# Performance work log

Measured on AMD Instinct MI355X. Metric: run time of the kernel, lower is better.

## Reference

```python
import math, functools
import jax, jax.numpy as jnp
from jax import lax

D_MODEL = 1024
BATCH = 4
SEQ = 4096
DEPTH = 1
DEC_BATCH = 128
DEC_SEQ = 4
PAST_LEN = 2048

A_GROUPS = ((128, 1), (512, 4), (2048, 16))
A_HEADS_PER_GROUP = 4
A_HEADS = 12
A_HEAD_DIM = 128
A_WIDTH = A_HEADS * A_HEAD_DIM
A_OUT = A_HEADS_PER_GROUP * A_HEAD_DIM
A_BLOCK = 128
G_HEADS = 8
G_DK = 128
G_DV = 128
G_QK = G_HEADS * G_DK
G_V = G_HEADS * G_DV
G_CONV_CH = 2 * G_QK + G_V
G_CONV = 4
G_CHUNK = 64
N_BRANCH = 2
D_FF = 2816
NORM_EPS = 1e-6
IN_SIZES = (A_WIDTH, A_WIDTH, A_WIDTH, G_CONV_CH, G_V, G_HEADS, G_HEADS, N_BRANCH * D_MODEL)
IN_WIDTH = 3 * A_WIDTH + G_CONV_CH + G_V + 2 * G_HEADS + N_BRANCH * D_MODEL


def _rms(x, w):
    xf = x.astype(jnp.float32)
    y = xf * lax.rsqrt(jnp.mean(xf * xf, axis=-1, keepdims=True) + NORM_EPS)
    return (y * w.astype(jnp.float32)).astype(x.dtype)


def _swiglu(x, w_gu, w_down):
    gate, up = jnp.split(x @ w_gu, 2, axis=-1)
    return (jax.nn.silu(gate) * up) @ w_down


def _split_cols(u, sizes):
    idx, acc = [], 0
    for s in sizes[:-1]:
        acc += s
        idx.append(acc)
    return jnp.split(u, idx, axis=-1)


def _alibi_slopes():
    return jnp.exp2(-8.0 * jnp.arange(1, A_HEADS + 1, dtype=jnp.float32) / A_HEADS)


def _dilated_prompt(q, k, v, window, dil, slopes):
    B, T, H, E = q.shape
    n = T // dil
    nb = -(-n // A_BLOCK)
    npad = nb * A_BLOCK
    wsub = window // dil

    def to_sub(a):
        a = a.reshape(B, n, dil, H, E).transpose(0, 2, 1, 3, 4)
        return jnp.pad(a, ((0, 0), (0, 0), (A_BLOCK, npad - n), (0, 0), (0, 0)))

    def band(a):
        a = to_sub(a)
        prev = a[:, :, :npad].reshape(B, dil, nb, A_BLOCK, H, E)
        cur = a[:, :, A_BLOCK:].reshape(B, dil, nb, A_BLOCK, H, E)
        return jnp.concatenate([prev, cur], axis=3)

    qs = to_sub(q)[:, :, A_BLOCK:].reshape(B, dil, nb, A_BLOCK, H, E)
    kb, vb = band(k), band(v)
    s = jnp.einsum('brnqhe,brnkhe->brnhqk', qs, kb, preferred_element_type=jnp.float32) * (E ** -0.5)
    qi = jnp.arange(A_BLOCK)[:, None]
    kj = jnp.arange(2 * A_BLOCK)[None, :]
    delta = A_BLOCK + qi - kj
    kpos = jnp.arange(nb)[:, None, None] * A_BLOCK + kj[None] - A_BLOCK
    valid = (delta >= 0) & (delta <= wsub) & (kpos >= 0)
    bias = -slopes.astype(jnp.float32)[:, None, None] * (dil * delta).astype(jnp.float32)
    s = jnp.where(valid[:, None], s + bias, -jnp.inf)
    m = jnp.max(s, axis=-1, keepdims=True)
    p = jnp.exp(s - m)
    den = jnp.sum(p, axis=-1)
    o = jnp.einsum('brnhqk,brnkhe->brnqhe', p, vb.astype(jnp.float32)) / jnp.swapaxes(den, -1, -2)[..., None]
    lse = jnp.swapaxes(m[..., 0] + jnp.log(den), -1, -2)
    o = o.reshape(B, dil, npad, H, E)[:, :, :n].transpose(0, 2, 1, 3, 4).reshape(B, T, H, E)
    lse = lse.reshape(B, dil, npad, H)[:, :, :n].transpose(0, 2, 1, 3).reshape(B, T, H)
    return o, lse


def _dilated_sample(q, k, v, kv_buf, window, dil, slopes):
    Bd, S, H, E = q.shape
    wb = kv_buf.shape[1]
    kc = jnp.concatenate([kv_buf[:, :, 0].astype(k.dtype), k], axis=1)
    vc = jnp.concatenate([kv_buf[:, :, 1].astype(v.dtype), v], axis=1)
    j = jnp.arange(window // dil + 1)
    idx = wb + jnp.arange(S)[:, None] - dil * j[None, :]
    valid = idx >= 0
    idx = jnp.maximum(idx, 0)
    kg = kc[:, idx]
    vg = vc[:, idx]
    s = jnp.einsum('bshe,bsjhe->bhsj', q, kg, preferred_element_type=jnp.float32) * (E ** -0.5)
    s = jnp.where(valid, s - slopes.astype(jnp.float32)[:, None, None] * (dil * j).astype(jnp.float32), -jnp.inf)
    m = jnp.max(s, axis=-1, keepdims=True)
    p = jnp.exp(s - m)
    den = jnp.sum(p, axis=-1)
    o = jnp.einsum('bhsj,bsjhe->bshe', p, vg.astype(jnp.float32)) / jnp.swapaxes(den, 1, 2)[..., None]
    lse = jnp.swapaxes(m[..., 0] + jnp.log(den), 1, 2)
    return o, lse


def _merge_groups(outs, lses, dtype):
    o = jnp.stack(outs, axis=0)
    w = jax.nn.softmax(jnp.stack(lses, axis=0), axis=0)
    o = jnp.sum(w[..., None] * o, axis=0)
    B, T = o.shape[:2]
    return o.reshape(B, T, A_OUT).astype(dtype)


def _group_heads(gi):
    return slice(gi * A_HEADS_PER_GROUP, (gi + 1) * A_HEADS_PER_GROUP)


def _attn_prompt(q, k, v, slopes):
    T = q.shape[1]
    outs, lses, rows = [], [], []
    for gi, (win, dil) in enumerate(A_GROUPS):
        hs = _group_heads(gi)
        kg, vg = k[:, :, hs], v[:, :, hs]
        o, l = _dilated_prompt(q[:, :, hs], kg, vg, win, dil, slopes[hs])
        keep = min(win, T)
        rows.append(jnp.stack([kg[:, T - keep:], vg[:, T - keep:]], axis=2))
        outs.append(o)
        lses.append(l)
    return _merge_groups(outs, lses, q.dtype), rows


def _attn_sample(q, k, v, bufs, slopes):
    outs, lses, rows = [], [], []
    for gi, (win, dil) in enumerate(A_GROUPS):
        hs = _group_heads(gi)
        kg, vg = k[:, :, hs], v[:, :, hs]
        o, l = _dilated_sample(q[:, :, hs], kg, vg, bufs[gi], win, dil, slopes[hs])
        rows.append(jnp.stack([kg, vg], axis=2))
        outs.append(o)
        lses.append(l)
    return _merge_groups(outs, lses, q.dtype), rows


def _short_conv(u, buf, w):
    T = u.shape[1]
    full = jnp.concatenate([buf, u], axis=1)
    y = full[:, :T] * w[0]
    for j in range(1, G_CONV):
        y = y + full[:, j:j + T] * w[j]
    return y, full[:, T:]


def _l2norm(x):
    return x * lax.rsqrt(jnp.sum(x * x, axis=-1, keepdims=True) + NORM_EPS)


def _gated_delta_chunked(q, k, v, g, beta, s0):
    B, T, H, _ = q.shape
    C = min(G_CHUNK, T)
    nc = -(-T // C)
    pad = nc * C - T

    def chunks(a):
        a = jnp.pad(a, ((0, 0), (0, pad)) + ((0, 0),) * (a.ndim - 2))
        a = a.reshape((B, nc, C) + a.shape[2:])
        return jnp.moveaxis(a, (1, 3), (0, 2))

    qc, kc, vc, gc, bc = (chunks(a) for a in (q, k, v, g, beta))
    gc = jnp.cumsum(gc, axis=-1)
    incl = jnp.tril(jnp.ones((C, C), bool))
    strict = jnp.tril(jnp.ones((C, C), bool), -1)
    decay = jnp.exp(jnp.where(incl, gc[..., :, None] - gc[..., None, :], -jnp.inf))
    kb = kc * bc[..., None]
    a_low = jnp.where(strict, jnp.einsum('nbhik,nbhjk->nbhij', kb, kc) * decay, 0.0)
    t_mat = a_low + jnp.eye(C, dtype=a_low.dtype)
    solve = functools.partial(lax.linalg.triangular_solve, left_side=True, lower=True, unit_diagonal=True)
    u = solve(t_mat, vc * bc[..., None])
    w = solve(t_mat, kb * jnp.exp(gc)[..., None])
    qk = jnp.einsum('nbhik,nbhjk->nbhij', qc, kc) * decay
    qg = qc * jnp.exp(gc)[..., None]
    kd = kc * jnp.exp(gc[..., -1:] - gc)[..., None]
    g_end = jnp.exp(gc[..., -1])

    def step(s, xs):
        u_i, w_i, qk_i, qg_i, kd_i, ge_i = xs
        v_new = u_i - jnp.einsum('bhck,bhkv->bhcv', w_i, s)
        o_i = jnp.einsum('bhck,bhkv->bhcv', qg_i, s) + jnp.einsum('bhcj,bhjv->bhcv', qk_i, v_new)
        s = s * ge_i[..., None, None] + jnp.einsum('bhck,bhcv->bhkv', kd_i, v_new)
        return s, o_i

    s_end, o = lax.scan(step, s0, (u, w, qk, qg, kd, g_end))
    o = jnp.transpose(o, (1, 0, 3, 2, 4)).reshape(B, nc * C, H, -1)[:, :T]
    return o, s_end


def _gated_deltanet(qkv, z, b_logit, a_logit, conv_buf, s0, conv_w, a_log, dt_bias, norm_w):
    B, T, _ = qkv.shape
    y, conv_new = _short_conv(qkv, conv_buf.astype(qkv.dtype), conv_w)
    y = jax.nn.silu(y.astype(jnp.float32))
    q, k, v = jnp.split(y, [G_QK, 2 * G_QK], axis=-1)
    q = _l2norm(q.reshape(B, T, G_HEADS, G_DK)) * (G_DK ** -0.5)
    k = _l2norm(k.reshape(B, T, G_HEADS, G_DK))
    v = v.reshape(B, T, G_HEADS, G_DV)
    beta = jax.nn.sigmoid(b_logit.astype(jnp.float32))
    g = -jnp.exp(a_log.astype(jnp.float32)) * jax.nn.softplus(a_logit.astype(jnp.float32) + dt_bias.astype(jnp.float32))
    o, s_new = _gated_delta_chunked(q, k, v, g, beta, s0.astype(jnp.float32))
    o = o * lax.rsqrt(jnp.mean(o * o, axis=-1, keepdims=True) + NORM_EPS) * norm_w.astype(jnp.float32)
    o = o * jax.nn.silu(z.astype(jnp.float32).reshape(B, T, G_HEADS, G_DV))
    return o.reshape(B, T, G_V).astype(qkv.dtype), conv_new, s_new


def _layer(x, attn_a, conv_buf, s0, norm_ffn1, w_ffn1_gu, w_ffn1_down, norm_mix, w_in, conv_w,
           gdn_a_log, gdn_dt_bias, gdn_norm, w_proj_a, w_proj_b, w_out, norm_ffn2, w_ffn2_gu, w_ffn2_down):
    B, T, _ = x.shape
    x = x + 0.5 * _swiglu(_rms(x, norm_ffn1), w_ffn1_gu, w_ffn1_down)
    h = _rms(x, norm_mix)
    qa, ka, va, qkv_b, z_b, b_b, a_b, gate = _split_cols(h @ w_in, IN_SIZES)
    heads = lambda t: t.reshape(B, T, A_HEADS, A_HEAD_DIM)
    o_a, kv_rows = attn_a(heads(qa), heads(ka), heads(va))
    o_b, conv_new, s_new = _gated_deltanet(qkv_b, z_b, b_b, a_b, conv_buf, s0, conv_w,
                                           gdn_a_log, gdn_dt_bias, gdn_norm)
    gt = jax.nn.sigmoid(gate.astype(jnp.float32))
    merged = (gt[..., :D_MODEL] * (o_a @ w_proj_a).astype(jnp.float32)
              + gt[..., D_MODEL:] * (o_b @ w_proj_b).astype(jnp.float32))
    x = x + merged.astype(x.dtype) @ w_out
    x = x + 0.5 * _swiglu(_rms(x, norm_ffn2), w_ffn2_gu, w_ffn2_down)
    return x, kv_rows, conv_new, s_new


def setup_inputs(seed: int = 0) -> dict:
    key = jax.random.key(seed)
    ks = jax.random.split(key, 24)
    f32 = jnp.float32
    nrm = lambda k, shape, scale: jax.random.normal(k, shape, f32) * scale
    gain = lambda k, shape: 1.0 + 0.02 * jax.random.normal(k, shape, f32)
    wins = [min(w, PAST_LEN) for (w, _) in A_GROUPS]
    kv_shape = lambda wb: (DEPTH, DEC_BATCH, wb, 2, A_HEADS_PER_GROUP, A_HEAD_DIM)
    dt = jnp.exp(jax.random.uniform(ks[14], (DEPTH, G_HEADS), f32, math.log(1e-3), math.log(0.1)))
    return {
        'x_prompt': nrm(ks[0], (BATCH, SEQ, D_MODEL), 1.0),
        'x_sample': nrm(ks[1], (DEC_BATCH, DEC_SEQ, D_MODEL), 1.0),
        'cache_kv_w128': nrm(ks[2], kv_shape(wins[0]), 1.0),
        'cache_kv_w512': nrm(ks[3], kv_shape(wins[1]), 1.0),
        'cache_kv_w2048': nrm(ks[4], kv_shape(wins[2]), 1.0),
        'state_conv': nrm(ks[5], (DEPTH, DEC_BATCH, G_CONV - 1, G_CONV_CH), 1.0),
        'state_ssm': nrm(ks[6], (DEPTH, DEC_BATCH, G_HEADS, G_DK, G_DV), 0.1),
# ... rest of the reference not shown
```

## Files before the change

### kernel.hip

```cpp
#include <hip/hip_runtime.h>
#include <cstdio>
#include <cstdint>
#define MK_N_LAUNCHES 1
namespace pg8 {
#define PG8_LAS __attribute__((address_space(3)))
typedef unsigned short bf16_t;
typedef short bf16x8 __attribute__((ext_vector_type(8)));
typedef float f32x4 __attribute__((ext_vector_type(4)));
typedef unsigned u32x4 __attribute__((ext_vector_type(4)));
constexpr int BM = 256, BK = 64, HALF = 128, HTB = HALF * BK * 2  , STAGE_BYTES = 8 * HTB, NXCD = 8, WGM = 8;

__host__ __device__ __forceinline__ int lds_byte(int r, int c) { const int st = (r >> 4) * 2 + (c >> 5), rr = r & 15, cc = c & 31, ob = rr * 64 + cc * 2; return st * 1024 + (ob ^ (((ob >> 9) & 1) << 5)); }
__host__ __device__ __forceinline__ void stage_rc(int b, int& R, int& C) { const int st = b / 1024, sb = b % 1024, swz = sb ^ (((sb >> 9) & 1) << 5); R = (st >> 1) * 16 + swz / 64; C = (st & 1) * 32 + (swz % 64) / 2; }
__host__ __device__ __forceinline__ int perm32(int rho) { const int n = rho >> 4, i = rho & 15; return 8 * (i >> 2) + 4 * n + (i & 3); }

struct Unit { int pm, pn; };
struct Gemm { const bf16_t* A; const bf16_t* Bt; int M, N, K; };
struct StaticOrder {
    int nM, nN, nwg, G, c;
    __host__ __device__ void init(int M, int N, int G_, int c_) { nM = M / BM; nN = N / BM; nwg = nM * nN; G = G_; c = c_; }
    __host__ __device__ bool next(int i, Unit& u) const {
        const long L = (long)i * G + c; if (L >= nwg) return false;
        int wgid = (int)L; { const int q = nwg / NXCD, r = nwg % NXCD, xcd = wgid % NXCD, off = wgid / NXCD; wgid = (xcd < r ? xcd * (q + 1) : r * (q + 1) + (xcd - r) * q) + off; }
        const int nig = WGM * nN, gid = wgid / nig, fm = gid * WGM, gsz = (nM - fm) < WGM ? (nM - fm) : WGM;
// ... 400 lines not shown
    volatile LAS unsigned* MISC;
    gu32* ctl;
    int tid, lane, wave, G, bx;
    const float* const* in; float* out; unsigned char* ws;
};
#define IN_XP 0
#define IN_XS 1
#define IN_C128 2
#define IN_C512 3
#define IN_C2048 4
#define IN_SCONV 5
#define IN_SSSM 6
#define IN_NF1 7
#define IN_W1GU 8
#define IN_W1D 9
#define IN_NMIX 10
#define IN_WIN 11
#define IN_CONVW 12
#define IN_ALOG 13
#define IN_DTB 14
#define IN_GNORM 15
#define IN_WPA 16
#define IN_WPB 17
#define IN_WOUT 18
#define IN_NF2 19
#define IN_W2GU 20
#define IN_W2D 21
#define IN_NOUT 22

template <class Map>
__device__ __forceinline__ void p0_transpose_item(const float* W, int K, int N, bf16* WT, const float* gain, LAS float* scr, int item, int lane, Map map) {
    const int nblk = (N + 31) / 32, kb = item / nblk, nb = item % nblk, k0 = 64 * kb, n0 = 32 * nb;
    const int nc = n0 + (lane & 31); const bool okc = nc < N;
#pragma unroll 8
    for (int i = 0; i < 32; ++i) { const int kk = 2 * i + (lane >> 5); float v = okc ? W[(size_t)(k0 + kk) * N + nc] : 0.f; if (gain) v *= gain[k0 + kk]; scr[kk * 33 + (lane & 31)] = v; }
    LDS_WAIT(); asm volatile("" ::: "memory");
    const int c = lane & 7;
#pragma unroll
    for (int j = 0; j < 4; ++j) { const int n = (lane >> 3) + 8 * j; const LAS float* s = scr + (8 * c) * 33 + n;
        v4u o; o.x = pk2(s[0 * 33], s[1 * 33]); o.y = pk2(s[2 * 33], s[3 * 33]); o.z = pk2(s[4 * 33], s[5 * 33]); o.w = pk2(s[6 * 33], s[7 * 33]);
        if (n0 + n < N) *(GAS v4u*)(WT + (size_t)map(n0 + n) * K + k0 + 8 * c) = o; }
    LDS_WAIT(); asm volatile("" ::: "memory");
}
struct MapId { __device__ __forceinline__ int operator()(int c) const { return c; } };
struct MapGU { __device__ __forceinline__ int operator()(int c) const { return c < FF ? 256 * (c >> 7) + (c & 127) : 256 * ((c - FF) >> 7) + 128 + ((c - FF) & 127); } };
struct MapIn { __device__ __forceinline__ int operator()(int c) const { return c < 8704 ? c : (c < 8720 ? U_BA + (c - 8704) : c - 16); } };

__device__ __forceinline__ void p0_prologue(Frame& F) {
    LAS float* scr = (LAS float*)(F.ldv + RING_OFF + F.wave * 16384);
    const int gw = F.bx * NWAVES + F.wave, NGW = F.G * NWAVES;
    bf16* W1A = (bf16*)(F.ws + WS_W1A); bf16* W1B = (bf16*)(F.ws + WS_W1B); bf16* WIN = (bf16*)(F.ws + WS_WIN); bf16* WPA = (bf16*)(F.ws + WS_WPA);
    bf16* WPB = (bf16*)(F.ws + WS_WPB); bf16* WOUT = (bf16*)(F.ws + WS_WOUT); bf16* W2A = (bf16*)(F.ws + WS_W2A); bf16* W2B = (bf16*)(F.ws + WS_W2B);
    constexpr int I_GU = (D / 64) * (NGU / 32), I_DN = (FF / 64) * (D / 32), I_IN = (D / 64) * ((NIN + 31) / 32), I_PA = (512 / 64) * (D / 32), I_DD = (D / 64) * (D / 32);
    constexpr int NITEMS = 2 * I_GU + 2 * I_DN + I_IN + I_PA + 2 * I_DD;
    for (int it = gw; it < NITEMS; it += NGW) {
        int r = it;
        if (r < I_GU) { p0_transpose_item(F.in[IN_W1GU], D, NGU, W1A, F.in[IN_NF1], scr, r, F.lane, MapGU()); continue; } r -= I_GU;
        if (r < I_GU) { p0_transpose_item(F.in[IN_W2GU], D, NGU, W2A, F.in[IN_NF2], scr, r, F.lane, MapGU()); continue; } r -= I_GU;
        if (r < I_DN) { p0_transpose_item(F.in[IN_W1D], FF, D, W1B, nullptr, scr, r, F.lane, MapId()); continue; } r -= I_DN;
        if (r < I_DN) { p0_transpose_item(F.in[IN_W2D], FF, D, W2B, nullptr, scr, r, F.lane, MapId()); continue; } r -= I_DN;
        if (r < I_IN) { p0_transpose_item(F.in[IN_WIN], D, NIN, WIN, F.in[IN_NMIX], scr, r, F.lane, MapIn()); continue; } r -= I_IN;
        if (r < I_PA) { p0_transpose_item(F.in[IN_WPA], 512, D, WPA, nullptr, scr, r, F.lane, MapId()); continue; } r -= I_PA;
        if (r < I_DD) { p0_transpose_item(F.in[IN_WPB], D, D, WPB, nullptr, scr, r, F.lane, MapId()); continue; } r -= I_DD;
        p0_transpose_item(F.in[IN_WOUT], D, D, WOUT, nullptr, scr, r, F.lane, MapId());
    }
    { const int gt = F.bx * 512 + F.tid, NT = F.G * 512; GAS v4u* z = (GAS v4u*)(WIN + (size_t)NIN * D);
      for (int i = gt; i < (NINP - NIN) * D / 8; i += NT) z[i] = (v4u){0u, 0u, 0u, 0u}; }
    bf16* XB = (bf16*)(F.ws + WS_XB); float* RSTD1 = (float*)(F.ws + WS_RSTD1);
    for (int m = gw; m < MT; m += NGW) {
        const float* xrow = (m < MP) ? F.in[IN_XP] + (size_t)m * D : F.in[IN_XS] + (size_t)(m - MP) * D;
        const GAS f32x4* xr = (const GAS f32x4*)xrow + F.lane; f32x4 v[4]; float s = 0.f;
#pragma unroll
        for (int j = 0; j < 4; ++j) { v[j] = xr[64 * j]; s += (v[j].x * v[j].x + v[j].y * v[j].y) + (v[j].z * v[j].z + v[j].w * v[j].w); }
        s = wave_sum(s);
        GAS v2u* o8 = (GAS v2u*)(XB + (size_t)m * D) + F.lane;
#pragma unroll
        for (int j = 0; j < 4; ++j) { v2u w; w.x = pk2(v[j].x, v[j].y); w.y = pk2(v[j].z, v[j].w); o8[64 * j] = w; }
        if (F.lane == 0) RSTD1[m] = rsqrtf(s * (1.0f / D) + EPS);
    }
}

__device__ __forceinline__ void final_norm(Frame& F) {
    const int gw = F.bx * NWAVES + F.wave, NGW = F.G * NWAVES;
    const float* ssq = (const float*)(F.ctl + CW_SSQ4); const GAS f32x4* nw = (const GAS f32x4*)F.in[IN_NOUT] + F.lane;
    f32x4 g[4];
#pragma unroll
    for (int j = 0; j < 4; ++j) g[j] = nw[64 * j];
    for (int m = gw; m < MT; m += NGW) {
        const float r = rsqrtf(ssq[m] * (1.0f / D) + EPS);
        GAS f32x4* xr = (GAS f32x4*)(F.out + O_Y + (size_t)m * D) + F.lane;
#pragma unroll
        for (int j = 0; j < 4; ++j) { f32x4 v = xr[64 * j]; xr[64 * j] = v * r * g[j]; }
    }
}

template <int K>
__device__ __forceinline__ void skinny_partial(const bf16* A, const bf16* Bt, int r0, int c0, int w, int lane, LAS unsigned char* part) {
    const int m16 = lane & 15, kg = lane >> 4;
    f32x4 acc[2][4];
#pragma unroll
    for (int i = 0; i < 2; ++i)
#pragma unroll
        for (int j = 0; j < 4; ++j) acc[i][j] = (f32x4){0.f, 0.f, 0.f, 0.f};
    const bf16* ap = A + (size_t)(r0 + m16) * K + w * (K / 8) + 8 * kg; const bf16* bp = Bt + (size_t)(c0 + m16) * K + w * (K / 8) + 8 * kg;
#pragma unroll 4
    for (int kb = 0; kb < K / 256; ++kb) {
        bf16x8 a[2], bq[4];
#pragma unroll
        for (int i = 0; i < 2; ++i) a[i] = *(const GAS bf16x8*)(ap + (size_t)16 * i * K + 32 * kb);
#pragma unroll
        for (int j = 0; j < 4; ++j) bq[j] = *(const GAS bf16x8*)(bp + (size_t)16 * j * K + 32 * kb);
// ... 46 lines not shown
        o.y = pk2(sigm(bflo(ga.y)) * aa[2] + sigm(bflo(gb.y)) * ab[2], sigm(bfhi(ga.y)) * aa[3] + sigm(bfhi(gb.y)) * ab[3]);
        *(GAS v2u*)(MG + (size_t)row * D + col) = o;
        WG_BARRIER();
    }
}
__device__ __forceinline__ void skinny_ba(Frame& F, const bf16* X1B, const bf16* WIN, const float* ssq, float* BA) {
    const int lane = F.lane, m16 = lane & 15, kg = lane >> 4;
    for (int t = F.bx * NWAVES + F.wave; t < MT / 16; t += F.G * NWAVES) {
        const int row = 16 * t + m16;
        f32x4 acc = {0.f, 0.f, 0.f, 0.f}; { const bf16* ap = X1B + (size_t)row * D + 8 * kg; const bf16* bp = WIN + (size_t)(U_BA + m16) * D + 8 * kg;
#pragma unroll 16
            for (int kb = 0; kb < D / 32; ++kb) acc = mfma16(*(const GAS bf16x8*)(bp + 32 * kb), *(const GAS bf16x8*)(ap + 32 * kb), acc); }
        *(GAS f32x4*)(BA + (size_t)row * 16 + 4 * kg) = acc * rsqrtf(ssq[row] * (1.0f / D) + EPS);
    }
}

constexpr int GP_QR = 0, GP_KR = 17408, GP_KT = 34816, GP_KBG = 53248, GP_BVT = 71680, GP_GKK = 90112, GP_GQK = 107520, GP_TI = 124928, GP_TAB = 134144;
constexpr int GKP = 68;
__device__ __forceinline__ f32x4 mfma4(float a, float b, f32x4 c) { return __builtin_amdgcn_mfma_f32_16x16x4f32(a, b, c, 0, 0, 0); }
__device__ __forceinline__ f32x4 prod_ll(const LAS float* A, int ra, int ca, const LAS float* B, int rb, int cb, f32x4 c, int m16, int kg) {
    const f32x4 av = *(const LAS f32x4*)(A + (ra + m16) * GKP + ca + 4 * kg);
#pragma unroll
    for (int t = 0; t < 4; ++t) c = mfma4(av[t], B[(rb + 4 * kg + t) * GKP + cb + m16], c);
    return c;
}
__device__ __forceinline__ f32x4 prod_lr(const LAS float* A, int ra, int ca, f32x4 x, f32x4 c, int m16, int kg) {
    const f32x4 av = *(const LAS f32x4*)(A + (ra + m16) * GKP + ca + 4 * kg);
#pragma unroll
    for (int t = 0; t < 4; ++t) c = mfma4(av[t], x[t], c);
    return c;
}
__device__ __forceinline__ float softplusf(float x) { return x > 20.f ? x : log1pf(__expf(x)); }

__device__ __forceinline__ void gdn_prep_unit(Frame& F, int b, int h, int n) {
    LAS unsigned char* L = F.ldv;
    LAS float* TAB = (LAS float*)(L + GP_TAB);
    LAS float* GKK = (LAS float*)(L + GP_GKK);
    LAS float* GQK = (LAS float*)(L + GP_GQK);
    const bf16* U = (const bf16*)(F.ws + WS_U); const float* BA = (const float*)(F.ws + WS_BA);
    const int tid = F.tid, lane = F.lane, wave = F.wave;
    const int uidx = (b * 8 + h) * 64 + n;
    unsigned char* rec = F.ws + WS_REC + (size_t)uidx * REC_BYTES;
    const int row_base = b * SEQ + 64 * n;
    const int gz_t = tid >> 3, gz_c = (tid & 7) * 16;
    const v4u zr0 = *(const GAS v4u*)(U + (size_t)(row_base + gz_t) * NINP + U_Z + h * 128 + gz_c), zr1 = *(const GAS v4u*)(U + (size_t)(row_base + gz_t) * NINP + U_Z + h * 128 + gz_c + 8);
    const int cv_cq = tid & 31, cv_tq = (tid >> 5) & 3, cv_tensor = tid >> 7, cv_c0 = 4 * cv_cq, cv_cw = cv_tensor * 1024 + h * 128 + cv_c0, cv_t0 = 16 * cv_tq;
    v2u raw[19]; f32x4 w0 = {0.f, 0.f, 0.f, 0.f}, w1 = w0, w2 = w0, w3 = w0;
    if (tid < 384) {
        w0 = *(const GAS f32x4*)(F.in[IN_CONVW] + cv_cw); w1 = *(const GAS f32x4*)(F.in[IN_CONVW] + 3072 + cv_cw); w2 = *(const GAS f32x4*)(F.in[IN_CONVW] + 2 * 3072 + cv_cw); w3 = *(const GAS f32x4*)(F.in[IN_CONVW] + 3 * 3072 + cv_cw);
#pragma unroll
        for (int i = 0; i < 19; ++i) { const int tok = 64 * n + cv_t0 - 3 + i; raw[i] = (v2u){0u, 0u}; if (tok >= 0) raw[i] = *(const GAS v2u*)(U + (size_t)(b * SEQ + tok) * NINP + U_QKVB + cv_cw); }
    }
    if (wave == 0) {
        const int t = lane; const float bl = BA[(size_t)(row_base + t) * 16 + h], al = BA[(size_t)(row_base + t) * 16 + 8 + h];
        const float beta = sigm(bl); const float g = -__expf(F.in[IN_ALOG][h]) * softplusf(al + F.in[IN_DTB][h]);
        float gc = g;
#pragma unroll
        for (int o = 1; o < 64; o <<= 1) { const float v = __shfl_up(gc, o); if (lane >= o) gc += v; }
        const float gl = __shfl(gc, 63);
        TAB[t] = beta; TAB[64 + t] = gc; TAB[128 + t] = __expf(gc); TAB[192 + t] = __expf(gl - gc);
        if (lane == 0) ((float*)(F.ws + WS_GE))[uidx] = __expf(gl);
    }
    WG_BARRIER();
    if (tid < 384) {
        const int tensor = cv_tensor, c0 = cv_c0, t0 = cv_t0;
        f32x4 x[19];
#pragma unroll
        for (int i = 0; i < 19; ++i) x[i] = (f32x4){bflo(raw[i].x), bfhi(raw[i].x), bflo(raw[i].y), bfhi(raw[i].y)};
        unsigned tp[4][8];
#pragma unroll
        for (int i = 0; i < 16; ++i) { f32x4 y = w0 * x[i] + w1 * x[i + 1] + w2 * x[i + 2] + w3 * x[i + 3];
#pragma unroll
            for (int e = 0; e < 4; ++e) y[e] = siluf(y[e]);
            if (tensor == 2) y = y * TAB[t0 + i];
            if (tensor < 2) { v2u pk; pk.x = pk2(y[0], y[1]); pk.y = pk2(y[2], y[3]); *(LAS v2u*)(L + (tensor == 0 ? GP_QR : GP_KR) + (t0 + i) * 272 + 2 * c0) = pk; }
            if (tensor > 0) {
#pragma unroll
                for (int e = 0; e < 4; ++e) { const unsigned bq = f2bf(y[e]); if (i & 1) tp[e][i >> 1] |= bq << 16; else tp[e][i >> 1] = bq; } }
        }
        if (tensor > 0) {
#pragma unroll
            for (int e = 0; e < 4; ++e) { LAS unsigned char* dst = L + (tensor == 1 ? GP_KT : GP_BVT) + (c0 + e) * 144 + 2 * t0;
                *(LAS v4u*)dst = (v4u){tp[e][0], tp[e][1], tp[e][2], tp[e][3]}; *(LAS v4u*)(dst + 16) = (v4u){tp[e][4], tp[e][5], tp[e][6], tp[e][7]}; } }
    }
    WG_BARRIER();
    {
        const int m16 = lane & 15, kg = lane >> 4;
        for (int job = wave; job < 24; job += 8) {
            int kind, it, jt;
            if (job < 20) { kind = job >= 10; int j = job % 10; it = 0; while (j > it) { j -= it + 1; ++it; } jt = j; }
            else { kind = 2; it = jt = job - 20; }
            const int abase = (kind == 2 ? GP_QR : GP_KR) + (16 * (kind == 1 ? jt : it) + m16) * 272 + 16 * kg;
            const int bbase = (kind == 0 ? GP_KR : GP_QR) + (16 * (kind == 0 ? jt : it) + m16) * 272 + 16 * kg;
            f32x4 acc = {0.f, 0.f, 0.f, 0.f};
#pragma unroll
            for (int kb = 0; kb < 4; ++kb) { const bf16x8 a = *(const LAS bf16x8*)(L + abase + 64 * kb), bb = *(const LAS bf16x8*)(L + bbase + 64 * kb); acc = mfma16(a, bb, acc); }
            if (kind == 0) {
#pragma unroll
                for (int jj = 0; jj < 4; ++jj) GKK[(16 * it + 4 * kg + jj) * GKP + 16 * jt + m16] = acc[jj];
            } else if (kind == 1) {
                *(LAS f32x4*)(GQK + (16 * it + m16) * 68 + 16 * jt + 4 * kg) = acc;
            } else {
#pragma unroll
                for (int jj = 0; jj < 4; ++jj) if (4 * kg + jj == m16) TAB[576 + 16 * it + m16] = acc[jj];
            }
        }
    }
    WG_BARRIER();
    if (tid < 64) {
        const int t = tid; const float rk = rsqrtf(GKK[t * GKP + t] + EPS), rq = rsqrtf(TAB[576 + t] + EPS) * 0.08838834764831845f;
        TAB[256 + t] = rk; TAB[320 + t] = rq; TAB[384 + t] = rq * TAB[128 + t]; TAB[448 + t] = rk * TAB[192 + t]; TAB[512 + t] = rk * TAB[t] * TAB[128 + t];
    }
    WG_BARRIER();
    {
        for (int e = tid; e < 4096; e += 512) { const int i = e >> 6, j = e & 63;
            if (j < i) GKK[i * GKP + j] = TAB[i] * TAB[256 + i] * TAB[256 + j] * GKK[i * GKP + j] * __expf(TAB[64 + i] - TAB[64 + j]); }
        const int m16 = lane & 15, kg = lane >> 4;
        { const int it = wave >> 1, kb2 = wave & 1, i = 16 * it + m16; const float sc = TAB[320 + i], gi = TAB[64 + i];
// ... 58 lines not shown
        if (wave == 0) {
            f32x4 Y = prod_ll(GKK, 48, 0, TIF, 0, 0, z4, m16, kg);
            Y = prod_ll(GKK, 48, 16, TIF, 16, 0, Y, m16, kg);
            Y = prod_ll(GKK, 48, 32, TIF, 32, 0, Y, m16, kg);
            f32x4 T = prod_lr(TIF, 48, 48, Y, z4, m16, kg);
#pragma unroll
            for (int jj = 0; jj < 4; ++jj) TIF[(48 + 4 * kg + jj) * GKP + m16] = -T[jj]; }
        WG_BARRIER();
        { const int row = tid >> 3, cg = tid & 7; v4u o = {0u, 0u, 0u, 0u};
          if ((cg >> 1) <= (row >> 4)) { const f32x4 a = *(const LAS f32x4*)(TIF + row * GKP + 8 * cg), c = *(const LAS f32x4*)(TIF + row * GKP + 8 * cg + 4);
              o.x = pk2(a[0], a[1]); o.y = pk2(a[2], a[3]); o.z = pk2(c[0], c[1]); o.w = pk2(c[2], c[3]); }
          *(LAS v4u*)(L + GP_TI + row * 144 + 16 * cg) = o; }
    }
    WG_BARRIER();
    {
        const int m16 = lane & 15, kg = lane >> 4;
#pragma unroll
        for (int it = 0; it < 4; ++it) {
            f32x4 au = {0.f, 0.f, 0.f, 0.f}, aw = {0.f, 0.f, 0.f, 0.f};
#pragma unroll
            for (int jb = 0; jb < 2; ++jb) {
                const bf16x8 ti = *(const LAS bf16x8*)(L + GP_TI + (16 * it + m16) * 144 + 64 * jb + 16 * kg);
                const bf16x8 bv = *(const LAS bf16x8*)(L + GP_BVT + (16 * wave + m16) * 144 + 64 * jb + 16 * kg);
                const bf16x8 kb = *(const LAS bf16x8*)(L + GP_KBG + (16 * wave + m16) * 144 + 64 * jb + 16 * kg);
                au = mfma16(ti, bv, au);
                aw = mfma16(kb, ti, aw);
            }
            v2u w; w.x = pk2(au[0], au[1]); w.y = pk2(au[2], au[3]);
            *(GAS v2u*)(rec + 57344 + ((wave * 4 + it) * 64 + lane) * 8) = w;
            v2u x; x.x = pk2(aw[0], aw[1]); x.y = pk2(aw[2], aw[3]);
            *(GAS v2u*)(rec + (it * 4 + (wave >> 1)) * 1024 + lane * 16 + (wave & 1) * 8) = x;
        }
    }
    { const unsigned zi[8] = {zr0.x, zr0.y, zr0.z, zr0.w, zr1.x, zr1.y, zr1.z, zr1.w}; unsigned zo[8];
#pragma unroll
      for (int i = 0; i < 8; ++i) { const float za = bflo(zi[i]), zb = bfhi(zi[i]); const f32x2 nw2 = *(const GAS f32x2*)(F.in[IN_GNORM] + gz_c + 2 * i);
          zo[i] = pk2(za * sigm(za) * nw2[0], zb * sigm(zb) * nw2[1]); }
      *(GAS v4u*)(rec + 73728 + (gz_t * 128 + gz_c) * 2) = (v4u){zo[0], zo[1], zo[2], zo[3]}; *(GAS v4u*)(rec + 73728 + (gz_t * 128 + gz_c + 8) * 2) = (v4u){zo[4], zo[5], zo[6], zo[7]}; }
    WG_BARRIER();
}

constexpr int SC_BUF = 57344, SC_OT = 2 * SC_BUF, SC_OTB = 17408, SC_RED = SC_OT + 2 * SC_OTB;
static_assert(SC_RED + 2048 <= LDSCTL_OFF, "scan LDS map");
__device__ __forceinline__ void gdn_scan_chain(Frame& F, int bh) {
#ifdef NO_SCAN
    return;
#endif
    LAS unsigned char* L = F.ldv;
    const int tid = F.tid, lane = F.lane, w = F.wave, m16 = lane & 15, kg = lane >> 4;
    const int b = bh >> 3, h = bh & 7;
    const unsigned char* rec0 = F.ws + WS_REC + (size_t)(bh * 64) * REC_BYTES;
    if (w >= 4) {
        const int ht = tid - 256; bf16* OB = (bf16*)(F.ws + WS_OB);
        v4u st[14];
#pragma unroll
        for (int i = 0; i < 14; ++i) st[i] = *(const GAS v4u*)(rec0 + (size_t)(i * 256 + ht) * 16);
#pragma unroll
        for (int i = 0; i < 14; ++i) *(LAS v4u*)(L + (i * 256 + ht) * 16) = st[i];
#pragma unroll
        for (int i = 0; i < 14; ++i) st[i] = *(const GAS v4u*)(rec0 + REC_BYTES + (size_t)(i * 256 + ht) * 16);
        WG_BARRIER();
        for (int m = 0; m < 65; ++m) {
            if (m + 1 <= 63) { LAS unsigned char* nb = L + ((m + 1) & 1) * SC_BUF;
#pragma unroll
                for (int i = 0; i < 14; ++i) *(LAS v4u*)(nb + (i * 256 + ht) * 16) = st[i]; }
            if (m + 2 <= 63) { const unsigned char* rec = rec0 + (size_t)(m + 2) * REC_BYTES;
#pragma unroll
                for (int i = 0; i < 14; ++i) st[i] = *(const GAS v4u*)(rec + (size_t)(i * 256 + ht) * 16); }
            if (m >= 1) {
                const LAS unsigned char* ot = L + SC_OT + ((m - 1) & 1) * SC_OTB; const LAS float* RED = (const LAS float*)(L + SC_RED) + ((m - 1) & 1) * 256;
                const int row0 = b * SEQ + 64 * (m - 1); const unsigned char* gzt = rec0 + (size_t)(m - 1) * REC_BYTES + 73728;
// ... 52 lines not shown
                LAS float* RED = (LAS float*)(L + SC_RED) + (m & 1) * 256; LAS unsigned char* ot = L + SC_OT + (m & 1) * SC_OTB;
#pragma unroll
                for (int mt = 0; mt < 4; ++mt)
#pragma unroll
                    for (int jj = 0; jj < 4; jj += 2) { const int t = 16 * mt + 4 * kg + jj;
#pragma unroll
                        for (int hf = 0; hf < 2; ++hf) { const unsigned pr = pk2(P[hf][4 + mt][jj], P[hf][4 + mt][jj + 1]);
                            *(LAS bf16*)(ot + t * 272 + (32 * w + 16 * hf + m16) * 2) = (bf16)(pr & 0xffffu); *(LAS bf16*)(ot + (t + 1) * 272 + (32 * w + 16 * hf + m16) * 2) = (bf16)(pr >> 16); } }
                float mine = 0.f;
#pragma unroll
                for (int mt = 0; mt < 4; ++mt)
#pragma unroll
                    for (int jj = 0; jj < 4; ++jj) { const float q = row_sum16(P[0][4 + mt][jj] * P[0][4 + mt][jj] + P[1][4 + mt][jj] * P[1][4 + mt][jj]); mine = (m16 == 4 * mt + jj) ? q : mine; }
                RED[(16 * (m16 >> 2) + 4 * kg + (m16 & 3)) * 4 + w] = mine;
            }
            WG_BARRIER();
        }
        float* so = F.out + O_SSMP + (size_t)bh * 16384;
#pragma unroll
        for (int hf = 0; hf < 2; ++hf)
#pragma unroll
            for (int mt = 0; mt < 8; ++mt)
#pragma unroll
                for (int jj = 0; jj < 4; ++jj) so[(16 * mt + 4 * kg + jj) * 128 + 32 * w + 16 * hf + m16] = S[hf][mt][jj];
    }
    WG_BARRIER();
}

__device__ __forceinline__ void gdn_sample_unit(Frame& F, int b, int h) {
    LAS float* L = (LAS float*)F.ldv;
    const int tid = F.tid, lane = F.lane, wave = F.wave;
    const bf16* U = (const bf16*)(F.ws + WS_U); const float* BA = (const float*)(F.ws + WS_BA);
    const int row0 = MP + 4 * b;
    LAS float* SC = L + 8704;
    if (tid < 4) { const float bl = BA[(size_t)(row0 + tid) * 16 + h], al = BA[(size_t)(row0 + tid) * 16 + 8 + h];
        SC[tid] = sigm(bl); SC[56 + tid] = -__expf(F.in[IN_ALOG][h]) * softplusf(al + F.in[IN_DTB][h]); }
    if (tid < 384) {
        const int tensor = tid >> 7, c = tid & 127, cw = tensor * 1024 + h * 128 + c, col = U_QKVB + cw;
        const float w0 = F.in[IN_CONVW][cw], w1 = F.in[IN_CONVW][3072 + cw], w2 = F.in[IN_CONVW][2 * 3072 + cw], w3 = F.in[IN_CONVW][3 * 3072 + cw];
        float x[7];
#pragma unroll
        for (int i = 0; i < 3; ++i) x[i] = F.in[IN_SCONV][((size_t)b * 3 + i) * 3072 + cw];
#pragma unroll
        for (int i = 0; i < 4; ++i) x[3 + i] = bf2f(U[(size_t)(row0 + i) * NINP + col]);
#pragma unroll
        for (int i = 0; i < 4; ++i) { const float v = w0 * x[i] + w1 * x[i + 1] + w2 * x[i + 2] + w3 * x[i + 3]; L[tensor * 512 + i * 128 + c] = siluf(v); }
    }
    WG_BARRIER();
    if (tid == 0) { float gc = 0.f;
#pragma unroll
        for (int i = 0; i < 4; ++i) { gc += SC[56 + i]; SC[4 + i] = gc; } SC[48] = __expf(gc); }
    { const int tensor = wave >> 2, s = wave & 3; const float a = L[tensor * 512 + s * 128 + lane], c2 = L[tensor * 512 + s * 128 + 64 + lane];
      const float ss = wave_sum(a * a + c2 * c2); if (lane == 0) SC[(tensor ? 8 : 12) + s] = rsqrtf(ss + EPS) * (tensor ? 1.f : 0.08838834764831845f); }
    WG_BARRIER();
#pragma unroll
    for (int r = 0; r < 4; ++r) { const int idx = 4 * wave + r, kind = idx >> 4, i = (idx >> 2) & 3, j = idx & 3;
        const LAS float* a = L + (kind ? 0 : 512) + i * 128; const LAS float* c2 = L + 512 + j * 128;
        const float d = wave_sum(a[lane] * c2[lane] + a[64 + lane] * c2[64 + lane]);
        if (lane == 0) SC[16 + idx] = d * SC[(kind ? 12 : 8) + i] * SC[8 + j]; }
    WG_BARRIER();
    float beta[4], gc[4], Ti[4][4], qkm[4][4];
#pragma unroll
    for (int i = 0; i < 4; ++i) { beta[i] = SC[i]; gc[i] = SC[4 + i]; }
    const float ge = SC[48];
    {
        float A[4][4];
#pragma unroll
        for (int i = 0; i < 4; ++i)
#pragma unroll
            for (int j = 0; j < 4; ++j) { const float dec = __expf(gc[i] - gc[j]); A[i][j] = (j < i) ? beta[i] * SC[16 + 4 * i + j] * dec : 0.f; qkm[i][j] = (j <= i) ? SC[32 + 4 * i + j] * dec : 0.f; }
#pragma unroll
        for (int i = 0; i < 4; ++i)
#pragma unroll
            for (int c = 0; c < 4; ++c) { float v = (i == c) ? 1.f : 0.f;
#pragma unroll
                for (int j = 0; j < 4; ++j) if (j < i) v -= A[i][j] * Ti[j][c];
                Ti[i][c] = v; }
    }
    { const int c = tid & 127, i = tid >> 7; float wv = 0.f, uv = 0.f;
#pragma unroll
      for (int j = 0; j < 4; ++j) { wv += Ti[i][j] * beta[j] * __expf(gc[j]) * SC[8 + j] * L[512 + j * 128 + c]; uv += Ti[i][j] * beta[j] * L[1024 + j * 128 + c]; }
      L[1536 + i * 128 + c] = wv; L[3072 + i * 128 + c] = uv;
      L[2048 + i * 128 + c] = L[i * 128 + c] * SC[12 + i] * __expf(gc[i]);
      L[2560 + i * 128 + c] = L[512 + i * 128 + c] * SC[8 + i] * __expf(gc[3] - gc[i]); }
    WG_BARRIER();
    const int dv = tid & 127, kq = tid >> 7;
    const float* S0 = F.in[IN_SSSM] + ((size_t)(b * 8 + h) * 128 + 32 * kq) * 128 + dv;
    float s[32];
#pragma unroll
    for (int i = 0; i < 32; ++i) s[i] = S0[(size_t)i * 128];
    float pw[4] = {0.f, 0.f, 0.f, 0.f}, pq[4] = {0.f, 0.f, 0.f, 0.f};
#pragma unroll
    for (int i = 0; i < 32; ++i)
#pragma unroll
        for (int c = 0; c < 4; ++c) { pw[c] += L[1536 + c * 128 + 32 * kq + i] * s[i]; pq[c] += L[2048 + c * 128 + 32 * kq + i] * s[i]; }
#pragma unroll
    for (int c = 0; c < 4; ++c) { L[3584 + (c * 4 + kq) * 128 + dv] = pw[c]; L[3584 + ((4 + c) * 4 + kq) * 128 + dv] = pq[c]; }
    WG_BARRIER();
    float vn[4], oo[4];
#pragma unroll
    for (int c = 0; c < 4; ++c) { const float ws_ = (L[3584 + (c * 4 + 0) * 128 + dv] + L[3584 + (c * 4 + 1) * 128 + dv]) + (L[3584 + (c * 4 + 2) * 128 + dv] + L[3584 + (c * 4 + 3) * 128 + dv]);
        vn[c] = L[3072 + c * 128 + dv] - ws_; }
#pragma unroll
    for (int c = 0; c < 4; ++c) { float o = (L[3584 + ((4 + c) * 4 + 0) * 128 + dv] + L[3584 + ((4 + c) * 4 + 1) * 128 + dv]) + (L[3584 + ((4 + c) * 4 + 2) * 128 + dv] + L[3584 + ((4 + c) * 4 + 3) * 128 + dv]);
#pragma unroll
        for (int j = 0; j < 4; ++j) o += qkm[c][j] * vn[j];
        oo[c] = o; }
    float* SO = F.out + O_SSMS + ((size_t)(b * 8 + h) * 128 + 32 * kq) * 128 + dv;
#pragma unroll
    for (int i = 0; i < 32; ++i) { float v = ge * s[i];
#pragma unroll
        for (int c = 0; c < 4; ++c) v += L[2560 + c * 128 + 32 * kq + i] * vn[c];
        SO[(size_t)i * 128] = v; }
    LAS float* RED = L + 8768;
    if (kq == 0) {
#pragma unroll
        for (int c = 0; c < 4; ++c) { const float q = wave_sum(oo[c] * oo[c]); if (lane == 0) RED[c * 2 + wave] = q; }
    }
    WG_BARRIER();
    if (kq == 0) {
        bf16* OB = (bf16*)(F.ws + WS_OB); const float nw = F.in[IN_GNORM][dv];
#pragma unroll
        for (int c = 0; c < 4; ++c) { const float rs = rsqrtf((RED[c * 2] + RED[c * 2 + 1]) * (1.0f / 128.0f) + EPS);
// ... 215 lines not shown
#define PHASE_MASK 0xFFF
#endif
#define IN(k) ((((PHASE_MASK) >> (k)) & 1) && lo <= (k) && (k) < hi)
#define SEAM(k) do { if (IN(k) && IN((k) + 1)) xcd_barrier(bar); } while (0)

    bf16* XB = (bf16*)(F.ws + WS_XB); bf16* ACT = (bf16*)(F.ws + WS_ACT); float* X1 = (float*)(F.ws + WS_X1); bf16* X1B = (bf16*)(F.ws + WS_X1B);
    bf16* UU = (bf16*)(F.ws + WS_U); float* BA = (float*)(F.ws + WS_BA); bf16* OB = (bf16*)(F.ws + WS_OB); bf16* OA = (bf16*)(F.ws + WS_OA);
    bf16* M1 = (bf16*)(F.ws + WS_M1); bf16* MG = (bf16*)(F.ws + WS_MG); float* X2 = (float*)(F.ws + WS_X2); bf16* X2B = (bf16*)(F.ws + WS_X2B);
    float* SSQ2 = (float*)(args.ws + WS_CTL) + CW_SSQ2; float* SSQ3 = (float*)(args.ws + WS_CTL) + CW_SSQ3; float* SSQ4 = (float*)(args.ws + WS_CTL) + CW_SSQ4;

#ifndef DUP_MASK
#define DUP_MASK 0
#endif
#define DUP(k) (((DUP_MASK) >> (k)) & 1)
    if (IN(0)) { p0_prologue(F); } SEAM(0);
    if (IN(1)) {
        pg8::Gemm g{XB, (const bf16*)(F.ws + WS_W1A), MT, NGU, D}; pg8::StaticOrder S; S.init(MT, NGU, F.G, F.bx);
        pg8::EpiSwiglu E{ACT, (const float*)(F.ws + WS_RSTD1), 0};
        pg8::gemm_phase<pg8::EpiSwiglu, pg8::StaticOrder, true, true>(F.lds + RING_OFF, g, S, E);
    } SEAM(1);
    if (IN(2)) {
        pg8::Gemm g{ACT, (const bf16*)(F.ws + WS_W1B), MP, D, FF}; pg8::StaticOrder S; S.init(MP, D, F.G, F.bx);
        pg8::EpiResid E{F.in[IN_XP], F.in[IN_XS] - (size_t)MP * D, X1, X1B, SSQ2, 0.5f};
        pg8::gemm_phase<pg8::EpiResid, pg8::StaticOrder, true, true>(F.lds + RING_OFF, g, S, E);
        if (args.sub & 8) skinny_resid<FF>(F, ACT, (const bf16*)(F.ws + WS_W1B), F.in[IN_XS] - (size_t)MP * D, X1, X1B, SSQ2, 0.5f);
    } SEAM(2);
    if (IN(3)) {
        pg8::Gemm g{X1B, (const bf16*)(F.ws + WS_WIN), MT, U_BA, D}; pg8::StaticOrder S; S.init(MT, U_BA, F.G, F.bx);
        pg8::EpiU E{UU, BA, SSQ2};
        pg8::gemm_phase<pg8::EpiU, pg8::StaticOrder, true, true>(F.lds + RING_OFF, g, S, E);
        skinny_ba(F, X1B, (const bf16*)(F.ws + WS_WIN), SSQ2, BA);
    } SEAM(3);
    if (IN(4)) {
        for (int i = F.bx; i < NREC + DB * 8; i += F.G) {
#ifndef PH4_MASK
#define PH4_MASK 7
#endif
            if (i < NREC) { if (args.sub & 1) { const int n = i >> 5, bh = i & 31; gdn_prep_unit(F, bh >> 3, bh & 7, n); } }
            else { if (args.sub & 2) { const int j = i - NREC; gdn_sample_unit(F, j >> 3, j & 7); } }
        }
        if (args.sub & 4) copy_outputs(F);
    } SEAM(4);
    if (IN(5)) {
        phase5(F, args.qi, args.sub);
    } SEAM(5);
    if (IN(6)) { attn_merge(F); } SEAM(6);
    if (IN(7)) {
        { pg8::Gemm g{OA, (const bf16*)(F.ws + WS_WPA), MP, D, 512}; pg8::StaticOrder S; S.init(MP, D, F.G, F.bx);
          pg8::EpiGate<0> E{UU, nullptr, M1};
          pg8::gemm_phase<pg8::EpiGate<0>, pg8::StaticOrder, true, true>(F.lds + RING_OFF, g, S, E); }
        { pg8::Gemm g{OB, (const bf16*)(F.ws + WS_WPB), MP, D, D}; pg8::StaticOrder S; S.init(MP, D, F.G, F.bx);
          pg8::EpiGate<1> E{UU, M1, MG};
          pg8::gemm_phase<pg8::EpiGate<1>, pg8::StaticOrder, true, true>(F.lds + RING_OFF, g, S, E); }
        if (args.sub & 8) skinny_merge(F, OA, (const bf16*)(F.ws + WS_WPA), OB, (const bf16*)(F.ws + WS_WPB), UU, MG);
    } SEAM(7);
    if (IN(8)) {
        pg8::Gemm g{MG, (const bf16*)(F.ws + WS_WOUT), MP, D, D}; pg8::StaticOrder S; S.init(MP, D, F.G, F.bx);
        pg8::EpiResid E{X1, X1, X2, X2B, SSQ3, 1.0f};
        pg8::gemm_phase<pg8::EpiResid, pg8::StaticOrder, true, true>(F.lds + RING_OFF, g, S, E);
        skinny_resid<D>(F, MG, (const bf16*)(F.ws + WS_WOUT), X1, X2, X2B, SSQ3, 1.0f);
    } SEAM(8);
    if (IN(9)) {
        pg8::Gemm g{X2B, (const bf16*)(F.ws + WS_W2A), MT, NGU, D}; pg8::StaticOrder S; S.init(MT, NGU, F.G, F.bx);
        pg8::EpiSwiglu E{ACT, SSQ3, 1};
        pg8::gemm_phase<pg8::EpiSwiglu, pg8::StaticOrder, true, true>(F.lds + RING_OFF, g, S, E);
    } SEAM(9);
    if (IN(10)) {
        pg8::Gemm g{ACT, (const bf16*)(F.ws + WS_W2B), MP, D, FF}; pg8::StaticOrder S; S.init(MP, D, F.G, F.bx);
        pg8::EpiResid E{X2, X2, F.out + O_Y, nullptr, SSQ4, 0.5f};
        pg8::gemm_phase<pg8::EpiResid, pg8::StaticOrder, true, true>(F.lds + RING_OFF, g, S, E);
        skinny_resid<FF>(F, ACT, (const bf16*)(F.ws + WS_W2B), X2, F.out + O_Y, nullptr, SSQ4, 0.5f);
    } SEAM(10);
    if (IN(11)) { final_norm(F); }
// ... 32 lines not shown
```

Baseline: 1.816 ms.

## Prefetch next GDN prep unit inputs and batch loads in prologue phases

Splits the gated-DeltaNet prep unit's global loads into a prefetch step, issued for the next work unit while the current unit does its MFMA work, so load latency overlaps compute. The gated-norm z output is moved earlier to free its registers before the prefetch. The sample unit's SSM state load is hoisted to the top of the function, and the weight-transpose and input-RMS prologue loops batch their loads (two rows per iteration, 32 weight loads before any LDS store) to get more memory requests in flight. The cost is higher register pressure, which could lower occupancy or cause spills, and prep and sample units are now scheduled in separate loops instead of one interleaved loop.

```diff
diff --git a/kernel.hip b/kernel.hip
--- a/kernel.hip
+++ b/kernel.hip
@@ -456,8 +456,14 @@
 __device__ __forceinline__ void p0_transpose_item(const float* W, int K, int N, bf16* WT, const float* gain, LAS float* scr, int item, int lane, Map map) {
     const int nblk = (N + 31) / 32, kb = item / nblk, nb = item % nblk, k0 = 64 * kb, n0 = 32 * nb;
     const int nc = n0 + (lane & 31); const bool okc = nc < N;
-#pragma unroll 8
-    for (int i = 0; i < 32; ++i) { const int kk = 2 * i + (lane >> 5); float v = okc ? W[(size_t)(k0 + kk) * N + nc] : 0.f; if (gain) v *= gain[k0 + kk]; scr[kk * 33 + (lane & 31)] = v; }
+    float wv[32];
+#pragma unroll
+    for (int i = 0; i < 32; ++i) { const int kk = 2 * i + (lane >> 5); wv[i] = okc ? W[(size_t)(k0 + kk) * N + nc] : 0.f; }
+    if (gain) {
+#pragma unroll
+        for (int i = 0; i < 32; ++i) wv[i] *= gain[k0 + 2 * i + (lane >> 5)]; }
+#pragma unroll
+    for (int i = 0; i < 32; ++i) scr[(2 * i + (lane >> 5)) * 33 + (lane & 31)] = wv[i];
     LDS_WAIT(); asm volatile("" ::: "memory");
     const int c = lane & 7;
 #pragma unroll
@@ -491,16 +497,23 @@
     { const int gt = F.bx * 512 + F.tid, NT = F.G * 512; GAS v4u* z = (GAS v4u*)(WIN + (size_t)NIN * D);
       for (int i = gt; i < (NINP - NIN) * D / 8; i += NT) z[i] = (v4u){0u, 0u, 0u, 0u}; }
     bf16* XB = (bf16*)(F.ws + WS_XB); float* RSTD1 = (float*)(F.ws + WS_RSTD1);
-    for (int m = gw; m < MT; m += NGW) {
-        const float* xrow = (m < MP) ? F.in[IN_XP] + (size_t)m * D : F.in[IN_XS] + (size_t)(m - MP) * D;
-        const GAS f32x4* xr = (const GAS f32x4*)xrow + F.lane; f32x4 v[4]; float s = 0.f;
-#pragma unroll
-        for (int j = 0; j < 4; ++j) { v[j] = xr[64 * j]; s += (v[j].x * v[j].x + v[j].y * v[j].y) + (v[j].z * v[j].z + v[j].w * v[j].w); }
-        s = wave_sum(s);
-        GAS v2u* o8 = (GAS v2u*)(XB + (size_t)m * D) + F.lane;
-#pragma unroll
-        for (int j = 0; j < 4; ++j) { v2u w; w.x = pk2(v[j].x, v[j].y); w.y = pk2(v[j].z, v[j].w); o8[64 * j] = w; }
-        if (F.lane == 0) RSTD1[m] = rsqrtf(s * (1.0f / D) + EPS);
+    for (int m0 = gw; m0 < MT; m0 += 2 * NGW) {
+        f32x4 v[2][4]; float s[2];
+#pragma unroll
+        for (int r = 0; r < 2; ++r) { const int m = m0 + r * NGW; s[r] = 0.f;
+            if (m < MT) { const float* xrow = (m < MP) ? F.in[IN_XP] + (size_t)m * D : F.in[IN_XS] + (size_t)(m - MP) * D; const GAS f32x4* xr = (const GAS f32x4*)xrow + F.lane;
+#pragma unroll
+                for (int j = 0; j < 4; ++j) v[r][j] = xr[64 * j]; } }
+#pragma unroll
+        for (int r = 0; r < 2; ++r) { const int m = m0 + r * NGW;
+            if (m < MT) {
+#pragma unroll
+                for (int j = 0; j < 4; ++j) s[r] += (v[r][j].x * v[r][j].x + v[r][j].y * v[r][j].y) + (v[r][j].z * v[r][j].z + v[r][j].w * v[r][j].w);
+                float t = row_sum16(s[r]); t += __shfl_xor(t, 16); t += __shfl_xor(t, 32);
+                GAS v2u* o8 = (GAS v2u*)(XB + (size_t)m * D) + F.lane;
+#pragma unroll
+                for (int j = 0; j < 4; ++j) { v2u w; w.x = pk2(v[r][j].x, v[r][j].y); w.y = pk2(v[r][j].z, v[r][j].w); o8[64 * j] = w; }
+                if (F.lane == 0) RSTD1[m] = rsqrtf(t * (1.0f / D) + EPS); } }
     }
 }
 
@@ -613,7 +626,21 @@
 }
 __device__ __forceinline__ float softplusf(float x) { return x > 20.f ? x : log1pf(__expf(x)); }
 
-__device__ __forceinline__ void gdn_prep_unit(Frame& F, int b, int h, int n) {
+struct PrepIn { v2u raw[19]; v4u zr0, zr1; f32x4 w0, w1, w2, w3; float bl, al; };
+__device__ __forceinline__ void prep_fetch(Frame& F, int b, int h, int n, PrepIn& in) {
+    const bf16* U = (const bf16*)(F.ws + WS_U); const float* BA = (const float*)(F.ws + WS_BA);
+    const int tid = F.tid, row_base = b * SEQ + 64 * n;
+    const int gz_t = tid >> 3, gz_c = (tid & 7) * 16;
+    in.zr0 = *(const GAS v4u*)(U + (size_t)(row_base + gz_t) * NINP + U_Z + h * 128 + gz_c); in.zr1 = *(const GAS v4u*)(U + (size_t)(row_base + gz_t) * NINP + U_Z + h * 128 + gz_c + 8);
+    const int cv_cq = tid & 31, cv_tq = (tid >> 5) & 3, cv_tensor = tid >> 7, cv_cw = cv_tensor * 1024 + h * 128 + 4 * cv_cq, cv_t0 = 16 * cv_tq;
+    if (tid < 384) {
+        in.w0 = *(const GAS f32x4*)(F.in[IN_CONVW] + cv_cw); in.w1 = *(const GAS f32x4*)(F.in[IN_CONVW] + 3072 + cv_cw); in.w2 = *(const GAS f32x4*)(F.in[IN_CONVW] + 2 * 3072 + cv_cw); in.w3 = *(const GAS f32x4*)(F.in[IN_CONVW] + 3 * 3072 + cv_cw);
+#pragma unroll
+        for (int i = 0; i < 19; ++i) { const int tok = 64 * n + cv_t0 - 3 + i; in.raw[i] = (v2u){0u, 0u}; if (tok >= 0) in.raw[i] = *(const GAS v2u*)(U + (size_t)(b * SEQ + tok) * NINP + U_QKVB + cv_cw); }
+    }
+    if (F.wave == 0) { in.bl = BA[(size_t)(row_base + F.lane) * 16 + h]; in.al = BA[(size_t)(row_base + F.lane) * 16 + 8 + h]; }
+}
+__device__ __forceinline__ void gdn_prep_unit(Frame& F, int b, int h, int n, PrepIn& in, bool has_next, int nb_, int nh_, int nn_) {
     LAS unsigned char* L = F.ldv;
     LAS float* TAB = (LAS float*)(L + GP_TAB);
     LAS float* GKK = (LAS float*)(L + GP_GKK);
@@ -624,16 +651,9 @@
     unsigned char* rec = F.ws + WS_REC + (size_t)uidx * REC_BYTES;
     const int row_base = b * SEQ + 64 * n;
     const int gz_t = tid >> 3, gz_c = (tid & 7) * 16;
-    const v4u zr0 = *(const GAS v4u*)(U + (size_t)(row_base + gz_t) * NINP + U_Z + h * 128 + gz_c), zr1 = *(const GAS v4u*)(U + (size_t)(row_base + gz_t) * NINP + U_Z + h * 128 + gz_c + 8);
-    const int cv_cq = tid & 31, cv_tq = (tid >> 5) & 3, cv_tensor = tid >> 7, cv_c0 = 4 * cv_cq, cv_cw = cv_tensor * 1024 + h * 128 + cv_c0, cv_t0 = 16 * cv_tq;
-    v2u raw[19]; f32x4 w0 = {0.f, 0.f, 0.f, 0.f}, w1 = w0, w2 = w0, w3 = w0;
-    if (tid < 384) {
-        w0 = *(const GAS f32x4*)(F.in[IN_CONVW] + cv_cw); w1 = *(const GAS f32x4*)(F.in[IN_CONVW] + 3072 + cv_cw); w2 = *(const GAS f32x4*)(F.in[IN_CONVW] + 2 * 3072 + cv_cw); w3 = *(const GAS f32x4*)(F.in[IN_CONVW] + 3 * 3072 + cv_cw);
-#pragma unroll
-        for (int i = 0; i < 19; ++i) { const int tok = 64 * n + cv_t0 - 3 + i; raw[i] = (v2u){0u, 0u}; if (tok >= 0) raw[i] = *(const GAS v2u*)(U + (size_t)(b * SEQ + tok) * NINP + U_QKVB + cv_cw); }
-    }
+    const int cv_cq = tid & 31, cv_tq = (tid >> 5) & 3, cv_tensor = tid >> 7, cv_c0 = 4 * cv_cq, cv_t0 = 16 * cv_tq;
     if (wave == 0) {
-        const int t = lane; const float bl = BA[(size_t)(row_base + t) * 16 + h], al = BA[(size_t)(row_base + t) * 16 + 8 + h];
+        const int t = lane; const float bl = in.bl, al = in.al;
         const float beta = sigm(bl); const float g = -__expf(F.in[IN_ALOG][h]) * softplusf(al + F.in[IN_DTB][h]);
         float gc = g;
 #pragma unroll
@@ -647,7 +667,8 @@
         const int tensor = cv_tensor, c0 = cv_c0, t0 = cv_t0;
         f32x4 x[19];
 #pragma unroll
-        for (int i = 0; i < 19; ++i) x[i] = (f32x4){bflo(raw[i].x), bfhi(raw[i].x), bflo(raw[i].y), bfhi(raw[i].y)};
+        for (int i = 0; i < 19; ++i) x[i] = (f32x4){bflo(in.raw[i].x), bfhi(in.raw[i].x), bflo(in.raw[i].y), bfhi(in.raw[i].y)};
+        const f32x4 w0 = in.w0, w1 = in.w1, w2 = in.w2, w3 = in.w3;
         unsigned tp[4][8];
 #pragma unroll
         for (int i = 0; i < 16; ++i) { f32x4 y = w0 * x[i] + w1 * x[i + 1] + w2 * x[i + 2] + w3 * x[i + 3];
@@ -665,6 +686,12 @@
                 *(LAS v4u*)dst = (v4u){tp[e][0], tp[e][1], tp[e][2], tp[e][3]}; *(LAS v4u*)(dst + 16) = (v4u){tp[e][4], tp[e][5], tp[e][6], tp[e][7]}; } }
     }
     WG_BARRIER();
+    { const unsigned zi[8] = {in.zr0.x, in.zr0.y, in.zr0.z, in.zr0.w, in.zr1.x, in.zr1.y, in.zr1.z, in.zr1.w}; unsigned zo[8];
+#pragma unroll
+      for (int i = 0; i < 8; ++i) { const float za = bflo(zi[i]), zb = bfhi(zi[i]); const f32x2 nw2 = *(const GAS f32x2*)(F.in[IN_GNORM] + gz_c + 2 * i);
+          zo[i] = pk2(za * sigm(za) * nw2[0], zb * sigm(zb) * nw2[1]); }
+      *(GAS v4u*)(rec + 73728 + (gz_t * 128 + gz_c) * 2) = (v4u){zo[0], zo[1], zo[2], zo[3]}; *(GAS v4u*)(rec + 73728 + (gz_t * 128 + gz_c + 8) * 2) = (v4u){zo[4], zo[5], zo[6], zo[7]}; }
+    if (has_next) prep_fetch(F, nb_, nh_, nn_, in);
     {
         const int m16 = lane & 15, kg = lane >> 4;
         for (int job = wave; job < 24; job += 8) {
@@ -789,11 +816,6 @@
             *(GAS v2u*)(rec + (it * 4 + (wave >> 1)) * 1024 + lane * 16 + (wave & 1) * 8) = x;
         }
     }
-    { const unsigned zi[8] = {zr0.x, zr0.y, zr0.z, zr0.w, zr1.x, zr1.y, zr1.z, zr1.w}; unsigned zo[8];
-#pragma unroll
-      for (int i = 0; i < 8; ++i) { const float za = bflo(zi[i]), zb = bfhi(zi[i]); const f32x2 nw2 = *(const GAS f32x2*)(F.in[IN_GNORM] + gz_c + 2 * i);
-          zo[i] = pk2(za * sigm(za) * nw2[0], zb * sigm(zb) * nw2[1]); }
-      *(GAS v4u*)(rec + 73728 + (gz_t * 128 + gz_c) * 2) = (v4u){zo[0], zo[1], zo[2], zo[3]}; *(GAS v4u*)(rec + 73728 + (gz_t * 128 + gz_c + 8) * 2) = (v4u){zo[4], zo[5], zo[6], zo[7]}; }
     WG_BARRIER();
 }
 
@@ -912,6 +934,11 @@
     const int tid = F.tid, lane = F.lane, wave = F.wave;
     const bf16* U = (const bf16*)(F.ws + WS_U); const float* BA = (const float*)(F.ws + WS_BA);
     const int row0 = MP + 4 * b;
+    const int dv = tid & 127, kq = tid >> 7;
+    const float* S0 = F.in[IN_SSSM] + ((size_t)(b * 8 + h) * 128 + 32 * kq) * 128 + dv;
+    float s[32];
+#pragma unroll
+    for (int i = 0; i < 32; ++i) s[i] = S0[(size_t)i * 128];
     LAS float* SC = L + 8704;
     if (tid < 4) { const float bl = BA[(size_t)(row0 + tid) * 16 + h], al = BA[(size_t)(row0 + tid) * 16 + 8 + h];
         SC[tid] = sigm(bl); SC[56 + tid] = -__expf(F.in[IN_ALOG][h]) * softplusf(al + F.in[IN_DTB][h]); }
@@ -964,11 +991,6 @@
       L[2048 + i * 128 + c] = L[i * 128 + c] * SC[12 + i] * __expf(gc[i]);
       L[2560 + i * 128 + c] = L[512 + i * 128 + c] * SC[8 + i] * __expf(gc[3] - gc[i]); }
     WG_BARRIER();
-    const int dv = tid & 127, kq = tid >> 7;
-    const float* S0 = F.in[IN_SSSM] + ((size_t)(b * 8 + h) * 128 + 32 * kq) * 128 + dv;
-    float s[32];
-#pragma unroll
-    for (int i = 0; i < 32; ++i) s[i] = S0[(size_t)i * 128];
     float pw[4] = {0.f, 0.f, 0.f, 0.f}, pq[4] = {0.f, 0.f, 0.f, 0.f};
 #pragma unroll
     for (int i = 0; i < 32; ++i)
@@ -1250,13 +1272,10 @@
         skinny_ba(F, X1B, (const bf16*)(F.ws + WS_WIN), SSQ2, BA);
     } SEAM(3);
     if (IN(4)) {
-        for (int i = F.bx; i < NREC + DB * 8; i += F.G) {
-#ifndef PH4_MASK
-#define PH4_MASK 7
-#endif
-            if (i < NREC) { if (args.sub & 1) { const int n = i >> 5, bh = i & 31; gdn_prep_unit(F, bh >> 3, bh & 7, n); } }
-            else { if (args.sub & 2) { const int j = i - NREC; gdn_sample_unit(F, j >> 3, j & 7); } }
-        }
+        if (args.sub & 1) { PrepIn pin; int i = F.bx;
+            if (i < NREC) prep_fetch(F, (i & 31) >> 3, i & 7, i >> 5, pin);
+            for (; i < NREC; i += F.G) { const int nx = i + F.G; gdn_prep_unit(F, (i & 31) >> 3, i & 7, i >> 5, pin, nx < NREC, (nx & 31) >> 3, nx & 7, nx >> 5); } }
+        if (args.sub & 2) for (int j = F.bx; j < DB * 8; j += F.G) gdn_sample_unit(F, j >> 3, j & 7);
         if (args.sub & 4) copy_outputs(F);
     } SEAM(4);
     if (IN(5)) {
```

Result: faster. 1.731 ms (-4.7%).
